# Performance work log

Hardware: AMD Instinct MI355X
Metric: run time of the kernel (lower is better)

Reference implementation:

```python
"""Hybrid bidirectional encoder trunk: DEPTH parallel-head-group layers + final RMSNorm.

Each layer:
  xn = RMSNorm(x)
  z  = xn @ w_in   (one combined projection; columns partitioned among head groups)
     -> [gMLP u | gMLP v | attn q | attn k | attn v | fourier channels]
  A: chunked spatial gating (gMLP): gelu, u * (W_s v + b) within chunks of 128 positions, 8 heads
  B: LongNet-style dilated attention, 16 heads, (window, dilation) in {(128,1),(512,4),(2048,16)},
     centred strided keys gathered per query, shared T5 relative bias, outputs combined by softmax denominators
  C: FNet-style Re(2-D DFT over (positions, group channels)) per channel group, then per-group linear map
  per-mixer RMSNorm (Hymba-style), concat over head groups, single output projection, residual add
  ConvFFN: RMSNorm, up-projection, centred depthwise conv (width 3), SiLU gate, down-projection, residual add
Input x: (BATCH, SEQ, D_MODEL) float32. Output: (BATCH, SEQ, D_MODEL).
"""
import jax, jax.numpy as jnp
from jax import lax
import numpy as np

D_MODEL = 2048
BATCH = 2
SEQ = 4096
DEPTH = 4

HEAD_DIM = 64
D_MIX = D_MODEL
GMLP_WIDTH = D_MIX // 4
ATTN_WIDTH = D_MIX // 2
FNET_WIDTH = D_MIX // 4
GMLP_HEADS = GMLP_WIDTH // HEAD_DIM
ATTN_HEADS = ATTN_WIDTH // HEAD_DIM
FNET_GROUPS = FNET_WIDTH // HEAD_DIM
CHUNK = 128
Q_BLOCK = 128
DILATED_PATTERNS = ((128, 1), (512, 4), (2048, 16))
REL_BUCKETS = 32
REL_MAX_DISTANCE = 1024
D_FF = 5632
CONV_WIDTH = 3
EPS = 1e-6
IN_WIDTH = 2 * GMLP_WIDTH + 3 * ATTN_WIDTH + FNET_WIDTH


def _rms_norm(x, g):
    xf = x.astype(jnp.float32)
    y = xf * lax.rsqrt(jnp.mean(xf * xf, axis=-1, keepdims=True) + EPS)
    return (y * g.astype(jnp.float32)).astype(x.dtype)


def _t5_bucket(rel):
    """Bidirectional T5 bucket of relative position rel = key_pos - query_pos (numpy, static)."""
    half = REL_BUCKETS // 2
    max_exact = half // 2
    n = np.abs(rel)
    nl = np.maximum(n, max_exact).astype(np.float32)
    large = max_exact + (np.log(nl / max_exact) / np.log(REL_MAX_DISTANCE / max_exact)
                         * (half - max_exact)).astype(np.int32)
    large = np.minimum(large, half - 1)
    b = np.where(n < max_exact, n, large) + (rel > 0).astype(np.int32) * half
    return b.astype(np.int32)


def _dilated_attention(q, k, v, rel_bias):
    """q,k,v: (B, S, H, hd). Each query attends to positions i + d*j, |d*j| <= window/2,
    for every (window, dilation) pattern; patterns merged by softmax-denominator weights."""
    bsz, seq, heads, hd = q.shape
    scale = hd ** -0.5
    patterns = []
    for window, dil in DILATED_PATTERNS:
        half = window // (2 * dil)
        offs = dil * np.arange(-half, half + 1, dtype=np.int32)
        bias = rel_bias[jnp.asarray(_t5_bucket(offs))].T.astype(jnp.float32)
        patterns.append((jnp.asarray(offs), bias))

    def block(i):
        start = i * Q_BLOCK
        qb = lax.dynamic_slice_in_dim(q, start, Q_BLOCK, axis=1)
        qpos = start + jnp.arange(Q_BLOCK, dtype=jnp.int32)
        outs, lses = [], []
        for offs, bias in patterns:
            idx = qpos[:, None] + offs[None, :]
            valid = (idx >= 0) & (idx < seq)
            idx = jnp.clip(idx, 0, seq - 1)
            kg = jnp.take(k, idx, axis=1)
            vg = jnp.take(v, idx, axis=1)
            logits = jnp.einsum('bqhd,bqkhd->bqhk', qb, kg).astype(jnp.float32) * scale
            logits = logits + bias[None, None]
            logits = jnp.where(valid[None, :, None, :], logits, -1e30)
            m = jnp.max(logits, axis=-1, keepdims=True)
            p = jnp.exp(logits - m)
            s = jnp.sum(p, axis=-1, keepdims=True)
            o = jnp.einsum('bqhk,bqkhd->bqhd', (p / s).astype(v.dtype), vg)
            outs.append(o.astype(jnp.float32))
            lses.append((m + jnp.log(s))[..., 0])
        w = jax.nn.softmax(jnp.stack(lses, axis=0), axis=0)
        out = jnp.sum(w[..., None] * jnp.stack(outs, axis=0), axis=0)
        return out.astype(q.dtype)

    ob = lax.map(block, jnp.arange(seq // Q_BLOCK))
    return jnp.transpose(ob, (1, 0, 2, 3, 4)).reshape(bsz, seq, heads * hd)


def _hybrid_layer(x, w_in, gmlp_ws, gmlp_b, fnet_w, mix_gain, w_out, norm_mix,
                  norm_ffn, ffn_up, ffn_conv_w, ffn_conv_b, ffn_down, rel_bias):
    bsz, seq, _ = x.shape
    xn = _rms_norm(x, norm_mix)
    z = xn @ w_in
    o1 = 2 * GMLP_WIDTH
    o2 = o1 + 3 * ATTN_WIDTH
    za, zq, zc = z[..., :o1], z[..., o1:o2], z[..., o2:]

    za = jax.nn.gelu(za, approximate=False)
    u, vg = za[..., :GMLP_WIDTH], za[..., GMLP_WIDTH:]
    vg = vg.reshape(bsz, seq // CHUNK, CHUNK, GMLP_HEADS, HEAD_DIM)
    gate = jnp.einsum('hij,bcjhd->bcihd', gmlp_ws, vg) + gmlp_b.T[None, None, :, :, None]
    a_out = u * gate.reshape(bsz, seq, GMLP_WIDTH)

    q = zq[..., :ATTN_WIDTH].reshape(bsz, seq, ATTN_HEADS, HEAD_DIM)
    k = zq[..., ATTN_WIDTH:2 * ATTN_WIDTH].reshape(bsz, seq, ATTN_HEADS, HEAD_DIM)
    v = zq[..., 2 * ATTN_WIDTH:].reshape(bsz, seq, ATTN_HEADS, HEAD_DIM)
    b_out = _dilated_attention(q, k, v, rel_bias)

    zc = zc.reshape(bsz, seq, FNET_GROUPS, HEAD_DIM).astype(jnp.float32)
    f = jnp.fft.fft2(zc, axes=(1, 3), norm='ortho').real.astype(x.dtype)
    c_out = jnp.einsum('bsgc,gce->bsge', f, fnet_w).reshape(bsz, seq, FNET_WIDTH)

    ga = mix_gain[:GMLP_WIDTH]
    gb = mix_gain[GMLP_WIDTH:GMLP_WIDTH + ATTN_WIDTH]
    gc = mix_gain[GMLP_WIDTH + ATTN_WIDTH:]
    mixed = jnp.concatenate([_rms_norm(a_out, ga), _rms_norm(b_out, gb), _rms_norm(c_out, gc)], axis=-1)
    x = x + mixed @ w_out

    hn = _rms_norm(x, norm_ffn)
    h = hn @ ffn_up
    hp = jnp.pad(h, ((0, 0), (1, 1), (0, 0)))
    h = hp[:, :-2] * ffn_conv_w[0] + hp[:, 1:-1] * ffn_conv_w[1] + hp[:, 2:] * ffn_conv_w[2] + ffn_conv_b
    g, up = h[..., :D_FF], h[..., D_FF:]
    x = x + (jax.nn.silu(g) * up) @ ffn_down
    return x


def setup_inputs(seed: int = 0) -> dict:
    key = jax.random.key(seed)
    ks = jax.random.split(key, 16)
    f32 = jnp.float32
    nrm = lambda k, shape, s: jax.random.normal(k, shape, f32) * s
    return {
        'x': nrm(ks[0], (BATCH, SEQ, D_MODEL), 1.0),
        'w_in': nrm(ks[1], (DEPTH, D_MODEL, IN_WIDTH), D_MODEL ** -0.5),
        'gmlp_ws': nrm(ks[2], (DEPTH, GMLP_HEADS, CHUNK, CHUNK), CHUNK ** -0.5),
        'gmlp_b': 1.0 + nrm(ks[3], (DEPTH, GMLP_HEADS, CHUNK), 0.01),
        'fnet_w': nrm(ks[4], (DEPTH, FNET_GROUPS, HEAD_DIM, HEAD_DIM), HEAD_DIM ** -0.5),
        'mix_gain': 1.0 + nrm(ks[5], (DEPTH, D_MIX), 0.01),
        'w_out': nrm(ks[6], (DEPTH, D_MIX, D_MODEL), D_MIX ** -0.5),
        'norm_mix': 1.0 + nrm(ks[7], (DEPTH, D_MODEL), 0.01),
        'norm_ffn': 1.0 + nrm(ks[8], (DEPTH, D_MODEL), 0.01),
        'ffn_up': nrm(ks[9], (DEPTH, D_MODEL, 2 * D_FF), D_MODEL ** -0.5),
        'ffn_conv_w': nrm(ks[10], (DEPTH, CONV_WIDTH, 2 * D_FF), CONV_WIDTH ** -0.5),
        'ffn_conv_b': nrm(ks[11], (DEPTH, 2 * D_FF), 0.01),
        'ffn_down': nrm(ks[12], (DEPTH, D_FF, D_MODEL), D_FF ** -0.5),
        'rel_bias': nrm(ks[13], (REL_BUCKETS, ATTN_HEADS), 0.5),
        'final_norm': 1.0 + nrm(ks[14], (D_MODEL,), 0.01),
    }


def reference(x, w_in, gmlp_ws, gmlp_b, fnet_w, mix_gain, w_out, norm_mix, norm_ffn,
              ffn_up, ffn_conv_w, ffn_conv_b, ffn_down, rel_bias, final_norm):
    for l in range(DEPTH):
        x = _hybrid_layer(x, w_in[l], gmlp_ws[l], gmlp_b[l], fnet_w[l], mix_gain[l], w_out[l],
                          norm_mix[l], norm_ffn[l], ffn_up[l], ffn_conv_w[l], ffn_conv_b[l],
                          ffn_down[l], rel_bias)
    return _rms_norm(x, final_norm)
```

## Files before the change

### kernel.hip

```cpp
#include <hip/hip_runtime.h>
#include <hip/hip_cooperative_groups.h>
#include <cstdio>
#include <cstdint>
namespace cg = cooperative_groups;

#ifndef ATT_NA
#define ATT_NA 8
#endif
#ifndef MK_PER_PHASE_LAUNCH
#define MK_PER_PHASE_LAUNCH 0
#endif

#define LAS __attribute__((address_space(3)))
typedef unsigned short bf16_t;
typedef short bf16x8 __attribute__((ext_vector_type(8)));
typedef short s16x4 __attribute__((ext_vector_type(4)));
typedef float f32x4 __attribute__((ext_vector_type(4)));
typedef float f32x2 __attribute__((ext_vector_type(2)));
typedef unsigned u32x4 __attribute__((ext_vector_type(4)));
typedef unsigned u32x2 __attribute__((ext_vector_type(2)));

constexpr int DM = 2048, SEQ = 4096, NTOK = 8192, DEPTH = 4;
constexpr int INW = 4608, ZW = 4096;
constexpr int DFF = 5632, DFF2 = 11264;
// ... 143 lines not shown
                    if (fr == 0) *(LAS f32x4*)(X + ((Bk * 2 + 0) * 2 + bj) * 128 + cl + 4 * n) = acc[ai][bj][0][n];
                    if (fr == 15) *(LAS f32x4*)(X + ((Bk * 2 + 1) * 2 + bj) * 128 + cl + 4 * n) = acc[ai][bj][3][n]; } }
        if (t < 256) { const int bj = t >> 7, c = t & 127; W[(0 * 2 + bj) * 128 + c] = wl[0]; W[(1 * 2 + bj) * 128 + c] = wl[1]; W[(2 * 2 + bj) * 128 + c] = wl[2]; W[(3 * 2 + bj) * 128 + c] = wl[3]; }
        asm volatile("s_waitcnt vmcnt(0) lgkmcnt(0)" ::: "memory"); __builtin_amdgcn_s_barrier(); asm volatile("" ::: "memory");
        const int j = u.flag;
        bf16_t* obase = (bf16_t*)u.O + cl;
#pragma unroll
        for (int n = 0; n < 2; ++n) {
            f32x4 wv[4][2];
#pragma unroll
            for (int k = 0; k < 4; ++k)
#pragma unroll
                for (int bj = 0; bj < 2; ++bj) wv[k][bj] = *(const LAS f32x4*)(W + (k * 2 + bj) * 128 + cl + 4 * n);
#pragma unroll
            for (int ai = 0; ai < 2; ++ai) { const int Bk = 2 * ai + wr;
#pragma unroll
                for (int m = 0; m < 4; ++m) {
                    const int r = 128 * ai + 64 * wr + 16 * m + fr, tb = 254 * j + r - 1;
                    f32x4 res[2];
#pragma unroll
                    for (int bj = 0; bj < 2; ++bj) {
                        const f32x4 cur = acc[ai][bj][m][n];
                        f32x4 pe, ne;
                        if (m > 0) { const f32x4 q = acc[ai][bj][m > 0 ? m - 1 : 0][n]; pe = (f32x4){dpp_ror1(q[0]), dpp_ror1(q[1]), dpp_ror1(q[2]), dpp_ror1(q[3])}; }
                        else pe = *(const LAS f32x4*)(X + (((Bk > 0 ? Bk - 1 : 0) * 2 + 1) * 2 + bj) * 128 + cl + 4 * n);
                        if (m < 3) { const f32x4 q = acc[ai][bj][m < 3 ? m + 1 : 3][n]; ne = (f32x4){dpp_rol1(q[0]), dpp_rol1(q[1]), dpp_rol1(q[2]), dpp_rol1(q[3])}; }
                        else ne = *(const LAS f32x4*)(X + (((Bk < 3 ? Bk + 1 : 3) * 2 + 0) * 2 + bj) * 128 + cl + 4 * n);
                        f32x4 pvv, nvv;
#pragma unroll
                        for (int e = 0; e < 4; ++e) {
                            float pv = __int_as_float(__builtin_amdgcn_update_dpp(__float_as_int(pe[e]), __float_as_int(cur[e]), 0x111, 0xf, 0xf, false));
                            float nv = __int_as_float(__builtin_amdgcn_update_dpp(__float_as_int(ne[e]), __float_as_int(cur[e]), 0x101, 0xf, 0xf, false));
                            if (ai == 0 && m == 0) pv = (tb == 0) ? 0.f : pv;
                            if (ai == 0 && m == 2) nv = (tb == SEQ - 1) ? 0.f : nv;
                            pvv[e] = pv; nvv[e] = nv; }
                        res[bj] = pvv * wv[0][bj] + (cur * wv[1][bj] + (nvv * wv[2][bj] + wv[3][bj]));
                    }
                    f32x4 y;
                    { const f32x4 G = res[0], t = G * -1.4426950408889634f;
                      f32x4 den; den[0] = __builtin_amdgcn_exp2f(t[0]); den[1] = __builtin_amdgcn_exp2f(t[1]); den[2] = __builtin_amdgcn_exp2f(t[2]); den[3] = __builtin_amdgcn_exp2f(t[3]);
                      den = den + 1.0f;
                      f32x4 rc; rc[0] = __builtin_amdgcn_rcpf(den[0]); rc[1] = __builtin_amdgcn_rcpf(den[1]); rc[2] = __builtin_amdgcn_rcpf(den[2]); rc[3] = __builtin_amdgcn_rcpf(den[3]);
                      y = (G * res[1]) * rc; }
                    u32x2 w; w.x = cvt_pk_bf16(y[0], y[1]); w.y = cvt_pk_bf16(y[2], y[3]);
                    if (r >= 1 && r <= 254 && tb < SEQ) *(u32x2*)(obase + (size_t)r * DFF + 4 * n) = w;
                } }
        }
    }
};

template <class Epi, class Sched>
__device__ __forceinline__ void gemm_phase(LAS unsigned char* lds, const int K, const int lda, const int ldb, const Sched& S, const Epi& E, const int bhalf_rows = 128) {
    const int tid = opaque_tid(), wid = __builtin_amdgcn_readfirstlane(tid >> 6), lane = tid & 63, wr = wid >> 2, wc = wid & 3, fr = lane & 15, fq = lane >> 4;
    const int nt = K / BK;
    unsigned voffA[2], voffB[2];
#pragma unroll
    for (int i = 0; i < 2; ++i) { int R, C; stage_rc(tid * 16 + i * 8192, R, C); const int Rb = Epi::PERM ? ((R & ~31) + perm32(R & 31)) : R;
        voffA[i] = (unsigned)(R * lda + C) * 2u; voffB[i] = (unsigned)(Rb * ldb + C) * 2u; }
    const size_t kstep = (size_t)(BK * 2);
    const size_t hstepA = (size_t)HALF * lda * 2, hstepB = (size_t)bhalf_rows * ldb * 2;
    const unsigned ldsw = (unsigned)wid * 1024u;
    const int aoff = lds_byte(wr * 64 + fr, fq * 8), boff = lds_byte(wc * 32 + fr, fq * 8);
#define PG8_SA(b, h) (((b) * 2 + (h)) * HTB)
#define PG8_SB(b, h) ((4 + (b) * 2 + (h)) * HTB)
#define PG8_STAGE(bufoff, gbase, voff) do { _Pragma("unroll") for (int _i = 0; _i < 2; ++_i) \
        __builtin_amdgcn_global_load_lds((const unsigned*)((const char*)(gbase) + (voff)[_i]), (LAS unsigned*)(lds + (bufoff) + ldsw + _i * 8192), 16, 0, 0); } while (0)
#define PG8_LDA(dst, b, h) do { _Pragma("unroll") for (int m = 0; m < 4; ++m) _Pragma("unroll") for (int k = 0; k < 2; ++k) dst[m][k] = *(const LAS bf16x8*)(lds + PG8_SA(b, h) + aoff + m * 2048 + k * 1024); } while (0)
#define PG8_LDB(dst, b, h) do { _Pragma("unroll") for (int n = 0; n < 2; ++n) _Pragma("unroll") for (int k = 0; k < 2; ++k) dst[n][k] = *(const LAS bf16x8*)(lds + PG8_SB(b, h) + boff + n * 2048 + k * 1024); } while (0)
#define PG8_MMA(ai, bj, At, Bt) do { __builtin_amdgcn_s_setprio(1); _Pragma("unroll") for (int m = 0; m < 4; ++m) _Pragma("unroll") for (int n = 0; n < 2; ++n) _Pragma("unroll") for (int k = 0; k < 2; ++k) \
        acc[ai][bj][m][n] = __builtin_amdgcn_mfma_f32_16x16x32_bf16(Bt[n][k], At[m][k], acc[ai][bj][m][n], 0, 0, 0); __builtin_amdgcn_s_setprio(0); } while (0)
#define PG8_WAIT_V(n) asm volatile("s_waitcnt vmcnt(" #n ")" ::: "memory")
#define PG8_WAIT_L(n) asm volatile("s_waitcnt lgkmcnt(" #n ")" ::: "memory")
#define PG8_BAR __builtin_amdgcn_s_barrier()
#define PG8_SCHED __builtin_amdgcn_sched_barrier(0)
    Unit cur, nxt; int ui = 0;
    if (!S.next(0, cur)) return;
    f32x4 acc[2][2][4][2];
#pragma unroll
    for (int a = 0; a < 2; ++a)
#pragma unroll
        for (int b = 0; b < 2; ++b)
#pragma unroll
            for (int m = 0; m < 4; ++m)
#pragma unroll
                for (int n = 0; n < 2; ++n) acc[a][b][m][n] = (f32x4){0.f, 0.f, 0.f, 0.f};
    bf16x8 At[4][2], B0[2][2], B1[2][2];
    const char* cA = cur.A; const char* cB = cur.B;
    PG8_STAGE(PG8_SB(0, 0), cB, voffB); PG8_STAGE(PG8_SB(0, 1), cB + hstepB, voffB); PG8_STAGE(PG8_SA(0, 0), cA, voffA); PG8_STAGE(PG8_SA(0, 1), cA + hstepA, voffA);
    if (wr == 1) PG8_BAR;
    PG8_WAIT_V(2); PG8_BAR;
    PG8_STAGE(PG8_SB(1, 0), cB + kstep, voffB); PG8_STAGE(PG8_SA(1, 0), cA + kstep, voffA); PG8_STAGE(PG8_SB(1, 1), cB + hstepB + kstep, voffB);
    PG8_WAIT_V(6); PG8_BAR;
    for (;;) {
        const bool has_next = S.next(ui + 1, nxt);
        const char* nA = has_next ? nxt.A : cA; const char* nB = has_next ? nxt.B : cB;
        for (int t = 0; t < nt; t += 2) {
            const bool last = (t == nt - 2);
            const char* a1 = cA + (size_t)(t + 1) * kstep;
            const char* a2 = last ? nA : cA + (size_t)(t + 2) * kstep; const char* b2 = last ? nB : cB + (size_t)(t + 2) * kstep;
            const char* a3 = a2 + kstep; const char* b3 = b2 + kstep;
            PG8_LDB(B0, 0, 0); PG8_LDB(B1, 0, 1); PG8_SCHED; PG8_LDA(At, 0, 0); PG8_STAGE(PG8_SA(1, 1), a1 + hstepA, voffA);
            PG8_WAIT_V(8); PG8_WAIT_L(0); PG8_BAR; PG8_MMA(0, 0, At, B0); PG8_MMA(0, 1, At, B1); PG8_BAR; PG8_SCHED;
            PG8_LDA(At, 0, 1); PG8_STAGE(PG8_SB(0, 0), b2, voffB); PG8_STAGE(PG8_SB(0, 1), b2 + hstepB, voffB); PG8_STAGE(PG8_SA(0, 0), a2, voffA);
            PG8_WAIT_V(8); PG8_WAIT_L(0); PG8_BAR; PG8_MMA(1, 0, At, B0); PG8_MMA(1, 1, At, B1); PG8_BAR; PG8_SCHED;
            PG8_LDB(B0, 1, 0); PG8_LDB(B1, 1, 1); PG8_SCHED; PG8_LDA(At, 1, 0); PG8_STAGE(PG8_SA(0, 1), a2 + hstepA, voffA);
            PG8_WAIT_V(8); PG8_WAIT_L(0); PG8_BAR; PG8_MMA(0, 0, At, B0); PG8_MMA(0, 1, At, B1); PG8_BAR; PG8_SCHED;
            PG8_LDA(At, 1, 1); PG8_STAGE(PG8_SB(1, 0), b3, voffB); PG8_STAGE(PG8_SB(1, 1), b3 + hstepB, voffB); PG8_STAGE(PG8_SA(1, 0), a3, voffA);
            PG8_WAIT_V(8); PG8_WAIT_L(0); PG8_BAR; PG8_MMA(1, 0, At, B0); PG8_MMA(1, 1, At, B1); PG8_BAR; PG8_SCHED;
        }
        if (wr == 0) PG8_BAR;
        E(acc, cur, wr, wc, fr, fq);
        if (!has_next) break;
#pragma unroll
        for (int a = 0; a < 2; ++a)
#pragma unroll
            for (int b = 0; b < 2; ++b)
#pragma unroll
                for (int m = 0; m < 4; ++m)
#pragma unroll
                    for (int n = 0; n < 2; ++n) acc[a][b][m][n] = (f32x4){0.f, 0.f, 0.f, 0.f};
        cur = nxt; cA = nA; cB = nB; ++ui;
        if (wr == 1) PG8_BAR;
    }
    PG8_WAIT_V(0);
    PG8_BAR;
#undef PG8_SA
#undef PG8_SB
#undef PG8_STAGE
#undef PG8_LDA
#undef PG8_LDB
#undef PG8_MMA
#undef PG8_WAIT_V
#undef PG8_WAIT_L
#undef PG8_BAR
#undef PG8_SCHED
}
}

struct Sched {
    int kind, G, c;
    const char* A0; const char* B0; char* O0; const float* R0;
    const char* A1; const char* B1; char* O1;
    int nM, nN, K;
    int r32;
    __device__ __forceinline__ static void order(int wgid, int nwg, int nM, int nN, int& pm, int& pn) {
        { const int q = nwg / 8, r = nwg % 8, xcd = wgid % 8, off = wgid / 8; wgid = (xcd < r ? xcd * (q + 1) : r * (q + 1) + (xcd - r) * q) + off; }
        const int nig = 8 * nN, gid = wgid / nig, fm = gid * 8, gsz = (nM - fm) < 8 ? (nM - fm) : 8;
        pm = fm + ((wgid % nig) % gsz); pn = (wgid % nig) / gsz;
    }
    __device__ __forceinline__ bool next(int i, pg8::Unit& u) const {
        const int L = i * G + c;
        if (kind == 0) {
            if (L < 512) { int pm, pn; order(L, 512, 32, 16, pm, pn);
                u.A = A0 + (size_t)pm * 256 * DM * 2; u.B = B0 + (size_t)pn * 256 * DM * 2; u.O = O0 + ((size_t)pm * 256 * ZW + pn * 256) * 2; u.R = nullptr; u.ldc = ZW; u.flag = 0; return true; }
            const int L1 = L - 512; if (L1 >= 128) return false;
            int pm, pn; order(L1, 128, 4, 32, pm, pn);
            u.A = A1 + (size_t)pm * 256 * DM * 2; u.B = B1 + (size_t)pn * 256 * DM * 2;
            u.O = O1 + ((size_t)(pn >> 4) * 512 * 8192 + (size_t)(pm & 1) * 256 * 8192 + (size_t)(pm >> 1) * 4096 + (size_t)(pn & 15) * 256) * 2;
            u.R = nullptr; u.ldc = 8192; u.flag = 0; return true;
        } else if (kind == 2) {
            if (L >= 128) return false;
            const int xcd = L & 7, j = L >> 3, ks = xcd & 3, pm = (xcd >> 2) * 4 + (j & 3), pn = j >> 2;
            u.A = A0 + ((size_t)pm * 256 * 8192 + (size_t)ks * 2048) * 2; u.B = B0 + ((size_t)pn * 256 * 8192 + (size_t)ks * 2048) * 2;
            u.O = O0 + ((((size_t)ks * 2 + (pn >> 1)) * 2048 + (size_t)pm * 256) * 512 + (size_t)(pn & 1) * 256) * 2; u.R = nullptr; u.ldc = 512; u.flag = 0; return true;
        } else if (kind == 3) {
            if (L >= nM * nN) return false;
            int pm, pn; order(L, nM * nN, nM, nN, pm, pn);
            u.A = A0 + (size_t)pm * 256 * K * 2; u.B = B0 + (size_t)pn * 256 * K * 2; u.O = O0 + ((size_t)pm * 256 * DM + pn * 256) * 2; u.R = (const float*)((const char*)R0 + ((size_t)pm * 256 * DM + pn * 256) * (r32 ? 4 : 2)); u.ldc = DM; u.flag = r32; return true;
        } else if (kind == 5) {
            if (L >= 34 * 44) return false;
            int pm, pn; order(L, 34 * 44, 34, 44, pm, pn);
            const int b = pm / 17, j = pm % 17; const long row0 = (long)b * SEQ + 254 * j - 1;
            u.A = A0 + row0 * DM * 2; u.B = B0 + (size_t)pn * 128 * DM * 2; u.O = O0 + (row0 * DFF + pn * 128) * 2; u.R = R0 + pn * 128; u.ldc = DFF; u.flag = j; return true;
        } else {
            if (L >= nM * nN) return false;
            int pm, pn; order(L, nM * nN, nM, nN, pm, pn);
            u.A = A0 + (size_t)pm * 256 * K * 2; u.B = B0 + (size_t)pn * 256 * K * 2; u.O = O0 + ((size_t)pm * 256 * DFF2 + pn * 256) * 2; u.R = nullptr; u.ldc = DFF2; u.flag = 0; return true;
        }
    }
};


#define XB_TMO      128
#define XB_XCNT(j)  (256  + 64 * (j))
#define XB_XSUB(j)  (1280 + 64 * (j))
#define XB_XGEN(j)  (2304 + 64 * (j))
#define XB_TOP      3328
#define XB_TOPGEN   3392
#define XCD_BAR_WORDS 3456
#define XB_SPIN_CAP (1u << 22)
__device__ __forceinline__ unsigned xb_ld(unsigned* p)              { return __hip_atomic_load(p, __ATOMIC_RELAXED, __HIP_MEMORY_SCOPE_AGENT); }
__device__ __forceinline__ unsigned xb_add(unsigned* p, unsigned v) { return __hip_atomic_fetch_add(p, v, __ATOMIC_RELAXED, __HIP_MEMORY_SCOPE_AGENT); }
__device__ __forceinline__ unsigned xb_xcc_id() { return (unsigned)__builtin_amdgcn_s_getreg((3 << 11) | 20) & 0xFu; }
#define XB_SPIN(cond, bar) do { unsigned _sp = 0; while (cond) { __builtin_amdgcn_s_sleep(1); \
    if ((++_sp & 255u) == 0u) { if (xb_ld(&(bar)[XB_TMO])) break; if (_sp > XB_SPIN_CAP) { atomicAdd(&(bar)[XB_TMO], 1u); break; } } } } while (0)
struct XcdBarrier { unsigned* bar; unsigned x; volatile LAS unsigned* st; };
__device__ __forceinline__ XcdBarrier xcd_barrier_post(unsigned* bar, volatile LAS unsigned* st) {
    XcdBarrier b; b.bar = bar; b.x = xb_xcc_id(); b.st = st;
    if (threadIdx.x == 0) (void)xb_add(&bar[XB_XCNT(b.x)], 1u);
    return b;
}
__device__ __forceinline__ void xcd_barrier_complete(unsigned* bar, unsigned x, unsigned& nloc, unsigned& nx) {
    const unsigned G = gridDim.x * gridDim.y * gridDim.z;
    unsigned sum, cnt, mine, sp = 0u;
    for (;;) {
        sum = 0u; cnt = 0u; mine = 0u;
#pragma unroll
        for (unsigned j = 0; j < 16; ++j) { const unsigned c = xb_ld(&bar[XB_XCNT(j)]); sum += c; cnt += (c > 0u) ? 1u : 0u; mine = (j == x) ? c : mine; }
        if (sum == G) break;
        __builtin_amdgcn_s_sleep(1);
        if ((++sp & 255u) == 0u) { if (xb_ld(&bar[XB_TMO])) break; if (sp > XB_SPIN_CAP) { atomicAdd(&bar[XB_TMO], 1u); break; } }
    }
    nloc = mine > 0u ? mine : 1u; nx = cnt > 0u ? cnt : 1u;
}
__device__ __forceinline__ void xcd_barrier(const XcdBarrier& b) {
    asm volatile("s_waitcnt vmcnt(0)" ::: "memory");
    __syncthreads();
    if (threadIdx.x == 0) {
        unsigned* bar = b.bar;
        __builtin_amdgcn_s_waitcnt(0);
        unsigned nloc = b.st[0], nx = b.st[1];
        if (nloc == 0u) { xcd_barrier_complete(bar, b.x, nloc, nx); b.st[0] = nloc; b.st[1] = nx; }
        const unsigned old = xb_add(&bar[XB_XSUB(b.x)], 1u);
        const unsigned gen = old / nloc;
        if (old + 1u == (gen + 1u) * nloc) {
            __builtin_amdgcn_fence(__ATOMIC_RELEASE, "agent");
            asm volatile("s_waitcnt vmcnt(0)" ::: "memory");
            const unsigned og = xb_add(&bar[XB_TOP], 1u);
            const unsigned tg = og / nx;
            if (og + 1u == (tg + 1u) * nx) xb_add(&bar[XB_TOPGEN], 1u);
            else XB_SPIN(xb_ld(&bar[XB_TOPGEN]) == tg, bar);
            __builtin_amdgcn_fence(__ATOMIC_ACQUIRE, "agent");
            xb_add(&bar[XB_XGEN(b.x)], 1u);
            asm volatile("s_waitcnt vmcnt(0)" ::: "memory");
        } else {
            XB_SPIN(xb_ld(&bar[XB_XGEN(b.x)]) == gen, bar);
            __builtin_amdgcn_fence(__ATOMIC_ACQUIRE, "agent");
            asm volatile("s_waitcnt vmcnt(0)" ::: "memory");
        }
    }
    __syncthreads();
}

struct Params {
    const float* x; const float* w_in; const float* gmlp_ws; const float* gmlp_b; const float* fnet_w; const float* mix_gain; const float* w_out; const float* norm_mix;
    const float* norm_ffn; const float* ffn_up; const float* conv_w; const float* conv_b; const float* ffn_down; const float* rel_bias; const float* final_norm;
    float* out; unsigned char* ws; int ph_lo, ph_hi;
};

__device__ __forceinline__ void transpose_item(const float* W, int ldw, int K, bf16_t* WT, int nblk, LAS float* scr, int item, int lane) {
    const int kb = item / nblk, nb = item % nblk, k0 = 64 * kb, n0 = 64 * nb;
    f32x4 v[16];
#pragma unroll
    for (int i = 0; i < 16; ++i) v[i] = *(const f32x4*)(W + (size_t)(k0 + (lane >> 4) + 4 * i) * ldw + n0 + (lane & 15) * 4);
#pragma unroll
    for (int i = 0; i < 16; ++i) { LAS float* d = scr + ((lane >> 4) + 4 * i) * 65 + (lane & 15) * 4; d[0] = v[i][0]; d[1] = v[i][1]; d[2] = v[i][2]; d[3] = v[i][3]; }
    LDS_WAIT();
    const int c = lane & 7;
#pragma unroll
    for (int j = 0; j < 8; ++j) { const int n = (lane >> 3) + 8 * j; const LAS float* s = scr + (8 * c) * 65 + n;
        u32x4 o; o.x = pk2(s[0 * 65], s[1 * 65]); o.y = pk2(s[2 * 65], s[3 * 65]); o.z = pk2(s[4 * 65], s[5 * 65]); o.w = pk2(s[6 * 65], s[7 * 65]);
        *(u32x4*)(WT + (size_t)(n0 + n) * K + k0 + 8 * c) = o; }
    LDS_WAIT();
}

__device__ __forceinline__ int t5_bucket(int rel) {
    const int n = rel < 0 ? -rel : rel; int b;
    if (n < 8) b = n; else { const float v = logf((float)n / 8.0f) / logf(128.0f) * 8.0f; int lg = 8 + (int)v; b = lg < 15 ? lg : 15; }
    return b + (rel > 0 ? 16 : 0);
}

constexpr int TI_IN = (DM / 64) * (ZW / 64), TI_OUT = (DM / 64) * (DM / 64), TI_UP = (DM / 64) * (DFF2 / 64), TI_DN = (DFF / 64) * (DM / 64), TI_L = TI_IN + TI_OUT + TI_UP + TI_DN;
constexpr int TI_DEFER = 9472;
__device__ __forceinline__ void transpose_range(const Params& p, LAS unsigned char* lds, int l, int lo, int hi, int gw, int NGW, int wave, int lane) {
    unsigned char* ws = p.ws; LAS float* scr = (LAS float*)(lds + wave * 16640);
    for (int it = lo + gw; it < hi; it += NGW) {
        int r = it;
        if (r < TI_IN) { transpose_item(p.w_in + (size_t)l * DM * INW, INW, DM, (bf16_t*)(ws + WS_WIN + l * SZ_WIN), ZW / 64, scr, r, lane); continue; } r -= TI_IN;
        if (r < TI_OUT) { transpose_item(p.w_out + (size_t)l * DM * DM, DM, DM, (bf16_t*)(ws + WS_WOUT + l * SZ_WOUT), DM / 64, scr, r, lane); continue; } r -= TI_OUT;
        if (r < TI_UP) { transpose_item(p.ffn_up + (size_t)l * DM * DFF2, DFF2, DM, (bf16_t*)(ws + WS_WUP + l * SZ_WUP), DFF2 / 64, scr, r, lane); continue; } r -= TI_UP;
        transpose_item(p.ffn_down + (size_t)l * DFF * DM, DM, DFF, (bf16_t*)(ws + WS_WDN + l * SZ_WDN), DM / 64, scr, r, lane);
    }
}

__device__ __forceinline__ void phase_prep(const Params& p, LAS unsigned char* lds) {
    const int tid = opaque_tid(), lane = tid & 63, wave = tid >> 6; const int bid = opaque_bid();
    unsigned char* ws = p.ws;
    {
        const int gw = bid * NWAVES + wave, NGW = gridDim.x * NWAVES; const bool defer = (gridDim.x == 256);
        for (int l = 0; l < (defer ? 1 : DEPTH); ++l) transpose_range(p, lds, l, 0, defer ? TI_IN : TI_L, gw, NGW, wave, lane);
    }
    __syncthreads();
    {
        LAS float* ctab = (LAS float*)lds;
        LAS float* Mf = (LAS float*)(lds + 1024);
        if (tid < 64) ctab[tid] = cospif((float)tid * (1.0f / 32.0f));
        for (int grp = bid; grp < DEPTH * 2 * 8 * 4; grp += gridDim.x) {
            const int l = grp >> 6, part = (grp >> 5) & 1, g = (grp >> 2) & 7, kc4 = grp & 3;
            __syncthreads();
            const float* fw = p.fnet_w + ((size_t)l * 8 + g) * 64 * 64;
            LAS float* FW = (LAS float*)(lds + 1024 + 16384);
            { const f32x4 f0 = *(const f32x4*)(fw + tid * 8), f1 = *(const f32x4*)(fw + tid * 8 + 4); *(LAS f32x4*)(FW + tid * 8) = f0; *(LAS f32x4*)(FW + tid * 8 + 4) = f1; }
            __syncthreads();
            for (int idx = tid; idx < 4096; idx += NTHREADS) { const int c = idx >> 6, e = idx & 63; float a = 0.f;
#pragma unroll 8
                for (int m = 0; m < 64; ++m) { const int ti = (c * m - (part ? 16 : 0)) & 63; a += ctab[ti] * FW[m * 64 + e]; }
                Mf[idx] = a * (1.0f / 512.0f); }
            __syncthreads();
#pragma unroll 1
            for (int kci = 0; kci < 4; ++kci) { const int kc = kc4 * 4 + kci; asm volatile("" ::: "memory");
            const int k = kc * 128 + (tid & 127), eg = tid >> 7;
            const float* row = p.w_in + ((size_t)l * DM + k) * INW + ZW + g * 64;
            float a[16];
#pragma unroll
            for (int j = 0; j < 16; ++j) a[j] = 0.f;
            f32x4 rw[16];
#pragma unroll
            for (int c4 = 0; c4 < 16; ++c4) rw[c4] = *(const f32x4*)(row + 4 * c4);
#pragma unroll
            for (int c4 = 0; c4 < 16; ++c4)
#pragma unroll
                for (int cc = 0; cc < 4; ++cc) { const float wv = rw[c4][cc]; const LAS f32x4* mp = (const LAS f32x4*)(Mf + (4 * c4 + cc) * 64 + eg * 16);
#pragma unroll
                    for (int j4 = 0; j4 < 4; ++j4) { const f32x4 mv = mp[j4]; a[4 * j4 + 0] += wv * mv[0]; a[4 * j4 + 1] += wv * mv[1]; a[4 * j4 + 2] += wv * mv[2]; a[4 * j4 + 3] += wv * mv[3]; } }
            bf16_t* wt = (bf16_t*)(ws + WS_WF + l * SZ_WF);
#pragma unroll
            for (int j = 0; j < 16; ++j) wt[(size_t)(part * 512 + g * 64 + eg * 16 + j) * DM + k] = (bf16_t)f2bf(a[j]);
            }
        }
    }
    {
        bf16_t* dft = (bf16_t*)(ws + WS_DFT);
        LAS float* ct = (LAS float*)(lds + 65536);
        __syncthreads();
        for (int i = tid; i < 4096; i += NTHREADS) ct[i] = cospif((float)i * (1.0f / 2048.0f));
        __syncthreads();
        const int gt = bid * NTHREADS + tid, NGT = gridDim.x * NTHREADS;
        for (int it = gt; it < 2048 * 1024; it += NGT) {
            const int k = it >> 10, s0 = (it & 1023) * 8, part = s0 >> 12, sb = s0 & 4095, sh = part ? 1024 : 0;
            float v[8];
#pragma unroll
            for (int j = 0; j < 8; ++j) v[j] = ct[(k * (sb + j) - sh) & 4095];
            u32x4 o; o.x = pk2(v[0], v[1]); o.y = pk2(v[2], v[3]); o.z = pk2(v[4], v[5]); o.w = pk2(v[6], v[7]);
            *(u32x4*)(dft + (size_t)k * 8192 + s0) = o;
        }
        __syncthreads();
    }
    {
        float* tab = (float*)(ws + WS_TAB);
        const int gt = bid * NTHREADS + tid;
        if (gt < 16 * 3 * 129) { const int h = gt / 387, r = gt % 387, pp = r / 129, j = r % 129 - 64; const int d = pp == 0 ? 1 : (pp == 1 ? 4 : 16);
            tab[(h * 3 + pp) * 132 + j + 64] = p.rel_bias[t5_bucket(d * j) * 16 + h]; }
    }
}

template <bool OUT_F32, bool IN_BF16>
__device__ __forceinline__ void phase_rmsnorm(const void* Xv, const float* gain, void* out) {
    const float* X = (const float*)Xv; const bf16_t* Xb = (const bf16_t*)Xv;
    const int tid = opaque_tid(), lane = tid & 63, wave = tid >> 6; const int bid = opaque_bid();
    const int gw = bid * NWAVES + wave, NGW = gridDim.x * NWAVES;
    f32x4 g[8];
#pragma unroll
    for (int j = 0; j < 8; ++j) g[j] = *(const f32x4*)(gain + 4 * lane + 256 * j);
    constexpr int RPT = 4;
    for (int m0 = gw; m0 < NTOK; m0 += RPT * NGW) {
        f32x4 v[RPT][8]; u32x2 t[RPT][8];
#pragma unroll
        for (int r = 0; r < RPT; ++r) { const int mr = m0 + r * NGW, mc = mr < NTOK ? mr : m0;
#pragma unroll
            for (int j = 0; j < 8; ++j) { if (IN_BF16) t[r][j] = ((const u32x2*)(Xb + (size_t)mc * DM) + lane)[64 * j]; else v[r][j] = ((const f32x4*)(X + (size_t)mc * DM) + lane)[64 * j]; } }
        float rs[RPT];
#pragma unroll
        for (int r = 0; r < RPT; ++r) { float sq = 0.f;
#pragma unroll
            for (int j = 0; j < 8; ++j) { if (IN_BF16) v[r][j] = (f32x4){bflo(t[r][j].x), bfhi(t[r][j].x), bflo(t[r][j].y), bfhi(t[r][j].y)};
                sq += (v[r][j].x * v[r][j].x + v[r][j].y * v[r][j].y) + (v[r][j].z * v[r][j].z + v[r][j].w * v[r][j].w); }
            rs[r] = 1.0f / sqrtf(wave_sum(sq) * (1.0f / DM) + EPS); }
#pragma unroll
        for (int r = 0; r < RPT; ++r) { const int m = m0 + r * NGW; if (m >= NTOK) continue;
            if (OUT_F32) { f32x4* o = (f32x4*)((float*)out + (size_t)m * DM) + lane;
#pragma unroll
                for (int j = 0; j < 8; ++j) o[64 * j] = v[r][j] * rs[r] * g[j];
            } else { u32x2* o = (u32x2*)((bf16_t*)out + (size_t)m * DM) + lane;
#pragma unroll
                for (int j = 0; j < 8; ++j) { const f32x4 y = v[r][j] * rs[r] * g[j]; u32x2 w; w.x = pk2(y.x, y.y); w.y = pk2(y.z, y.w); o[64 * j] = w; } } }
    }
}

constexpr int VROW = 144;
__device__ __forceinline__ s16x4 tr_read(const LAS unsigned char* p) { return __builtin_bit_cast(s16x4, __builtin_amdgcn_ds_read_tr16_b64_v4i16((LAS s16x4*)p)); }

__device__ __forceinline__ void phase_gmlp(const Params& p, int l, LAS unsigned char* lds) {
    const int tid = opaque_tid(), lane = tid & 63, wave = tid >> 6, fr = lane & 15, g = lane >> 4; const int bid = opaque_bid();
    const bf16_t* Z = (const bf16_t*)(p.ws + WS_Z); bf16_t* AO = (bf16_t*)(p.ws + WS_AO);
    const bool deal = (gridDim.x == 256);
    for (int ui = 0; ui < (deal ? (bid >= 128 ? 4 : 0) : (512 - bid + (int)gridDim.x - 1) / (int)gridDim.x); ++ui) { const int unit = deal ? (bid - 128) + 128 * ui : bid + ui * (int)gridDim.x; if (unit >= 512) break;
        const int h = unit & 7, ch = (unit >> 3) & 31, b = unit >> 8;
        const size_t row0 = (size_t)b * SEQ + ch * 128;
        u32x4 vch[2];
#pragma unroll
        for (int i = 0; i < 2; ++i) { const int cidx = tid + i * NTHREADS, r = cidx >> 3, c8 = cidx & 7; vch[i] = *(const u32x4*)(Z + (row0 + r) * ZW + 512 + h * 64 + c8 * 8); }
        const float* wsr = p.gmlp_ws + (((size_t)l * 8 + h) * 128 + wave * 16 + fr) * 128 + 8 * g;
        f32x4 a0[4], a1[4];
#pragma unroll
        for (int ks = 0; ks < 4; ++ks) { a0[ks] = *(const f32x4*)(wsr + 32 * ks); a1[ks] = *(const f32x4*)(wsr + 32 * ks + 4); }
        const f32x4 bias4 = *(const f32x4*)(p.gmlp_b + ((size_t)l * 8 + h) * 128 + wave * 16 + 4 * g);
        bf16_t uraw[4][4];
#pragma unroll
        for (int dt = 0; dt < 4; ++dt)
#pragma unroll
            for (int e = 0; e < 4; ++e) uraw[dt][e] = Z[(row0 + wave * 16 + 4 * g + e) * ZW + h * 64 + 16 * dt + fr];
        __syncthreads();
#pragma unroll
        for (int i = 0; i < 2; ++i) { const int cidx = tid + i * NTHREADS, r = cidx >> 3, c8 = cidx & 7;
            float t8[8]; unpack8(vch[i], t8);
            const f32x2 g0 = pg8::gelu_pk((f32x2){t8[0], t8[1]}), g1 = pg8::gelu_pk((f32x2){t8[2], t8[3]}), g2 = pg8::gelu_pk((f32x2){t8[4], t8[5]}), g3 = pg8::gelu_pk((f32x2){t8[6], t8[7]});
            u32x4 w; w.x = pk2(g0.x, g0.y); w.y = pk2(g1.x, g1.y); w.z = pk2(g2.x, g2.y); w.w = pk2(g3.x, g3.y);
            *(LAS u32x4*)(lds + r * VROW + c8 * 16) = w; }
        __syncthreads();
        bf16x8 af[4];
#pragma unroll
        for (int ks = 0; ks < 4; ++ks) { u32x4 w; w.x = pk2(a0[ks].x, a0[ks].y); w.y = pk2(a0[ks].z, a0[ks].w); w.z = pk2(a1[ks].x, a1[ks].y); w.w = pk2(a1[ks].z, a1[ks].w); af[ks] = __builtin_bit_cast(bf16x8, w); }
        const int q = (lane & 15) >> 2, pp = lane & 3;
        float ug[4][4];
#pragma unroll
        for (int dt = 0; dt < 4; ++dt) { const f32x2 a = pg8::gelu_pk((f32x2){bflo((unsigned)uraw[dt][0]), bflo((unsigned)uraw[dt][1])}), b2 = pg8::gelu_pk((f32x2){bflo((unsigned)uraw[dt][2]), bflo((unsigned)uraw[dt][3])});
            ug[dt][0] = a.x; ug[dt][1] = a.y; ug[dt][2] = b2.x; ug[dt][3] = b2.y; }
#pragma unroll
        for (int dt = 0; dt < 4; ++dt) {
            f32x4 acc = (f32x4){0.f, 0.f, 0.f, 0.f};
#pragma unroll
            for (int ks = 0; ks < 4; ++ks) {
                const LAS unsigned char* base = lds + (32 * ks + 8 * g + q) * VROW + (16 * dt + 4 * pp) * 2;
                const s16x4 lo = tr_read(base), hi = tr_read(base + 4 * VROW);
                const bf16x8 bfr = (bf16x8){lo[0], lo[1], lo[2], lo[3], hi[0], hi[1], hi[2], hi[3]};
                acc = __builtin_amdgcn_mfma_f32_16x16x32_bf16(af[ks], bfr, acc, 0, 0, 0);
            }
#pragma unroll
            for (int e = 0; e < 4; ++e) { const size_t tok = row0 + wave * 16 + 4 * g + e; const int col = h * 64 + 16 * dt + fr;
                const float uu = ug[dt][e];
                AO[tok * 512 + col] = (bf16_t)f2bf(uu * (acc[e] + bias4[e])); }
        }
    }
}

constexpr int ATT_TILE = 272 * VROW;
__device__ __forceinline__ void phase_attn(const Params& p, LAS unsigned char* lds) {
    const int tid = opaque_tid(), lane = tid & 63, wave = tid >> 6, qi = lane & 15, g = lane >> 4; const int bid = opaque_bid();
    const bf16_t* Z = (const bf16_t*)(p.ws + WS_Z); bf16_t* BO = (bf16_t*)(p.ws + WS_BO); float* LSE = (float*)(p.ws + WS_LSE);
    const float* TAB = (const float*)(p.ws + WS_TAB);
    LAS unsigned char* kl = lds; LAS unsigned char* vl = lds + ATT_TILE; LAS float* tabl = (LAS float*)(lds + 2 * ATT_TILE);
    constexpr float L2E = 1.4426950408889634f;
    constexpr int NJOB = 3072;
    __syncthreads();
    if (tid < 288) { const int which = tid / 144, off = tid % 144; unsigned z0; asm volatile("v_mov_b32 %0, 0" : "=v"(z0)); *(LAS u32x4*)(lds + which * ATT_TILE + 256 * VROW + off * 16) = (u32x4){z0, z0, z0, z0}; }
    u32x4 pre[8]; bf16x8 qpre[2]; float tabv = 0.f; unsigned okm = 0u;
#define ATT_DECODE(j, pp_, b_, h_, cls_, T_, lg_) do { pp_ = (j) >> 10; const int r_ = (j) & 1023, bh_ = r_ >> 5, rr_ = r_ & 31; lg_ = 2 * pp_; b_ = bh_ >> 4; h_ = bh_ & 15; cls_ = rr_ >> (5 - lg_); T_ = rr_ & ((32 >> lg_) - 1); } while (0)
#define ATT_PREFETCH(j) do { int pp_, b_, h_, cls_, T_, lg_; ATT_DECODE(j, pp_, b_, h_, cls_, T_, lg_); const bf16_t* Zb = Z + (size_t)b_ * SEQ * ZW + h_ * 64; const int Sd = SEQ >> lg_; okm = 0u; \
        _Pragma("unroll") for (int i = 0; i < 8; ++i) { const int idx = tid + 512 * (i & 3), row = idx >> 3, ch = idx & 7, u = 128 * T_ - 64 + row; const bool ok = (u >= 0) && (u < Sd); const int pos = cls_ + ((ok ? u : 0) << lg_); \
            okm |= ok ? (1u << i) : 0u; pre[i] = *(const u32x4*)(Zb + (size_t)pos * ZW + 2048 + (i >> 2) * 1024 + ch * 8); } \
        { const int qpos = cls_ + ((128 * T_ + 16 * wave + qi) << lg_); const bf16_t* qp = Zb + (size_t)qpos * ZW + 1024 + 16 * g; qpre[0] = *(const bf16x8*)qp; qpre[1] = *(const bf16x8*)(qp + 8); } \
        tabv = TAB[(h_ * 3 + pp_) * 132 + ((tid >= 16 && tid < 145) ? tid - 16 : 0)]; } while (0)
    const bool deal = (gridDim.x == 256);
    const int n_mine = deal ? (bid < 128 ? ATT_NA : 24 - ATT_NA) : (bid < NJOB ? (NJOB - bid + (int)gridDim.x - 1) / (int)gridDim.x : 0);
    const int vb = ((bid & 127) & 7) * 16 + ((bid & 127) >> 3);
#define ATT_JOB(idx) (deal ? (bid < 128 ? (idx) * 128 + vb : 128 * ATT_NA + (idx) * 128 + vb) : (bid + (idx) * (int)gridDim.x))
    if (n_mine > 0) ATT_PREFETCH(ATT_JOB(0));
    for (int jidx = 0; jidx < n_mine; ++jidx) { const int job = ATT_JOB(jidx);
        int pp, b, h, cls, T, lg; ATT_DECODE(job, pp, b, h, cls, T, lg);
        __syncthreads();
#pragma unroll
        for (int i = 0; i < 8; ++i) { const int idx = tid + 512 * (i & 3), row = idx >> 3, ch = idx & 7; *(LAS u32x4*)(lds + (i >> 2) * ATT_TILE + row * VROW + ch * 16) = ((okm >> i) & 1u) ? pre[i] : (u32x4){0u, 0u, 0u, 0u}; }
        if (tid < 160) tabl[tid] = (tid >= 16 && tid < 145) ? tabv * L2E : 0.f;
        const bf16x8 q0 = qpre[0], q1 = qpre[1];
        __syncthreads();
        if (jidx + 1 < n_mine) ATT_PREFETCH(ATT_JOB(jidx + 1));
        const int rowbase = 16 * wave, Sd = SEQ >> lg;
        f32x4 s[9];
        const LAS float* tb = tabl + (16 + 4 * g - qi);
        float tv[9][4];
        {
            bf16x8 kfr[9][2];
#define ATT_KLD(t) do { const LAS unsigned char* kp = kl + (rowbase + 16 * (t) + qi) * VROW + 32 * g; kfr[t][0] = *(const LAS bf16x8*)kp; kfr[t][1] = *(const LAS bf16x8*)(kp + 16); } while (0)
            ATT_KLD(0); ATT_KLD(1); ATT_KLD(2);
            __builtin_amdgcn_sched_barrier(0);
#pragma unroll
            for (int t = 0; t < 9; ++t) {
                if (t + 3 < 9) ATT_KLD(t + 3);
#pragma unroll
                for (int e = 0; e < 4; ++e) tv[t][e] = tb[16 * t + e];
                f32x4 a = (f32x4){0.f, 0.f, 0.f, 0.f};
                a = __builtin_amdgcn_mfma_f32_16x16x32_bf16(kfr[t][0], q0, a, 0, 0, 0); a = __builtin_amdgcn_mfma_f32_16x16x32_bf16(kfr[t][1], q1, a, 0, 0, 0); s[t] = a;
                __builtin_amdgcn_sched_barrier(0);
            }
#undef ATT_KLD
        }
        const int q4 = (lane & 15) >> 2, p4 = lane & 3;
        s16x4 vlo[2][4], vhi[2][4];
#define ATT_VLD(kb, slot) do { _Pragma("unroll") for (int dt = 0; dt < 4; ++dt) { const LAS unsigned char* base = vl + (rowbase + 32 * (kb) + 4 * g + q4) * VROW + (16 * p4 + 4 * dt) * 2; \
            vlo[slot][dt] = tr_read(base); vhi[slot][dt] = tr_read(base + 16 * VROW); } } while (0)
        ATT_VLD(0, 0);
        __builtin_amdgcn_sched_barrier(0);
        float mx = -1e30f;
        const int ukey0 = 128 * T - 64 + rowbase + 4 * g;
#pragma unroll
        for (int t = 0; t < 9; ++t)
#pragma unroll
            for (int e = 0; e < 4; ++e) {
                bool valid = (unsigned)(ukey0 + 16 * t + e) < (unsigned)Sd;
                if (t == 0) valid = valid && (4 * g + e >= qi);
                if (t == 8) valid = valid && (4 * g + e <= qi);
                const float xr = s[t][e] * (0.125f * L2E) + tv[t][e];
                const float xv = valid ? xr : -1e30f; s[t][e] = xv; mx = fmaxf(mx, xv); }
        mx = fmaxf(mx, __shfl_xor(mx, 16)); mx = fmaxf(mx, __shfl_xor(mx, 32));
        float lsum = 0.f;
#pragma unroll
        for (int t = 0; t < 9; ++t)
#pragma unroll
            for (int e = 0; e < 4; ++e) { const float pv = __builtin_amdgcn_exp2f(s[t][e] - mx); s[t][e] = pv; lsum += pv; }
        lsum += __shfl_xor(lsum, 16); lsum += __shfl_xor(lsum, 32);
        f32x4 o[4];
#pragma unroll
        for (int dt = 0; dt < 4; ++dt) o[dt] = (f32x4){0.f, 0.f, 0.f, 0.f};
        __builtin_amdgcn_sched_barrier(0);
#pragma unroll
        for (int kb = 0; kb < 5; ++kb) {
            if (kb + 1 < 5) ATT_VLD(kb + 1, (kb + 1) & 1);
            u32x4 pw; pw.x = pk2(s[2 * kb][0], s[2 * kb][1]); pw.y = pk2(s[2 * kb][2], s[2 * kb][3]);
            if (kb < 4) { pw.z = pk2(s[2 * kb + 1][0], s[2 * kb + 1][1]); pw.w = pk2(s[2 * kb + 1][2], s[2 * kb + 1][3]); } else { pw.z = 0u; pw.w = 0u; }
            const bf16x8 pf = __builtin_bit_cast(bf16x8, pw);
#pragma unroll
            for (int dt = 0; dt < 4; ++dt) {
                const s16x4 lo = vlo[kb & 1][dt], hi = vhi[kb & 1][dt];
                const bf16x8 vf = (bf16x8){lo[0], lo[1], lo[2], lo[3], hi[0], hi[1], hi[2], hi[3]};
                o[dt] = __builtin_amdgcn_mfma_f32_16x16x32_bf16(vf, pf, o[dt], 0, 0, 0);
            }
            __builtin_amdgcn_sched_barrier(0);
        }
#undef ATT_VLD
        const float inv = 1.0f / lsum;
        u32x4 w0, w1;
        w0.x = pk2(o[0][0] * inv, o[0][1] * inv); w0.y = pk2(o[0][2] * inv, o[0][3] * inv); w0.z = pk2(o[1][0] * inv, o[1][1] * inv); w0.w = pk2(o[1][2] * inv, o[1][3] * inv);
        w1.x = pk2(o[2][0] * inv, o[2][1] * inv); w1.y = pk2(o[2][2] * inv, o[2][3] * inv); w1.z = pk2(o[3][0] * inv, o[3][1] * inv); w1.w = pk2(o[3][2] * inv, o[3][3] * inv);
        const size_t tok = (size_t)b * SEQ + cls + ((128 * T + 16 * wave + qi) << lg);
        bf16_t* op = BO + ((size_t)pp * NTOK + tok) * 1024 + h * 64 + 16 * g;
        *(u32x4*)op = w0; *(u32x4*)(op + 8) = w1;
        if (g == 0) LSE[((size_t)pp * NTOK + tok) * 16 + h] = mx + __builtin_amdgcn_logf(lsum);
    }
#undef ATT_DECODE
#undef ATT_PREFETCH
#undef ATT_JOB
}

__device__ __forceinline__ void phase_r2048(const Params& p) {
    const int tid = opaque_tid(), lane = tid & 63, wave = tid >> 6; const int bid = opaque_bid();
    const bf16_t* T = (const bf16_t*)(p.ws + WS_T); float* R = (float*)(p.ws + WS_R2048);
    const bool deal = (gridDim.x == 256);
    const int gw = deal ? (bid - 128) * NWAVES + wave : bid * NWAVES + wave, NGW = deal ? 128 * NWAVES : (int)gridDim.x * NWAVES;
    if (deal && bid < 128) return;
    for (int job = gw; job < 1024; job += NGW) {
        const u32x4* tp = (const u32x4*)(T + (size_t)job * 8192) + lane; float acc = 0.f;
#pragma unroll
        for (int j = 0; j < 8; ++j) { float v[8]; unpack8(tp[64 * j], v); acc += ((v[0] - v[1]) + (v[2] - v[3])) + ((v[4] - v[5]) + (v[6] - v[7])); }
        acc = wave_sum(acc);
        if (lane == 0) R[job] = acc;
    }
}

__device__ __forceinline__ void phase_mixnorm(const Params& p, int l) {
    const int tid = opaque_tid(), lane = tid & 63, wave = tid >> 6; const int bid = opaque_bid();
    const int gw = bid * NWAVES + wave, NGW = gridDim.x * NWAVES;
    const bf16_t* __restrict__ AO = (const bf16_t*)(p.ws + WS_AO); const bf16_t* __restrict__ BO = (const bf16_t*)(p.ws + WS_BO); const float* __restrict__ CP = (const float*)(p.ws + WS_CP);
    bf16_t* __restrict__ MIX = (bf16_t*)(p.ws + WS_MIX);
    const float* __restrict__ gn = p.mix_gain + (size_t)l * DM;
#pragma unroll 4
    for (int m = gw; m < NTOK; m += NGW) {
        float a[8], bb[16], c[8];
        { const u32x4 w = *(const u32x4*)(AO + (size_t)m * 512 + lane * 8); a[0] = bflo(w.x); a[1] = bfhi(w.x); a[2] = bflo(w.y); a[3] = bfhi(w.y); a[4] = bflo(w.z); a[5] = bfhi(w.z); a[6] = bflo(w.w); a[7] = bfhi(w.w); }
        { const float* __restrict__ LSE = (const float*)(p.ws + WS_LSE); const int head = lane >> 2;
            const float l0 = LSE[((size_t)0 * NTOK + m) * 16 + head], l1 = LSE[((size_t)1 * NTOK + m) * 16 + head], l2 = LSE[((size_t)2 * NTOK + m) * 16 + head];
            const float lm = fmaxf(l0, fmaxf(l1, l2)); float wp[3] = {__builtin_amdgcn_exp2f(l0 - lm), __builtin_amdgcn_exp2f(l1 - lm), __builtin_amdgcn_exp2f(l2 - lm)};
            const float wi = 1.0f / (wp[0] + wp[1] + wp[2]);
#pragma unroll
            for (int j = 0; j < 16; ++j) bb[j] = 0.f;
#pragma unroll
            for (int pp = 0; pp < 3; ++pp) { const float wgt = wp[pp] * wi;
#pragma unroll
                for (int i = 0; i < 2; ++i) { const u32x4 w = *(const u32x4*)(BO + ((size_t)pp * NTOK + m) * 1024 + lane * 16 + i * 8); float t8[8]; unpack8(w, t8);
#pragma unroll
                    for (int j = 0; j < 8; ++j) bb[8 * i + j] += wgt * t8[j]; } } }
#pragma unroll
        for (int j = 0; j < 8; ++j) c[j] = 0.f;
        { const int b = m >> 12, k = m & 4095, kk = k < 2048 ? k : 4096 - k; const float sg = k < 2048 ? -1.0f : 1.0f;
// ... 138 lines not shown
```

Before: 3.780 ms.

## Fuse gMLP GELU into the projection GEMM epilogue and widen RMSNorm vector accesses

The GEMM scheduler now sets a flag on the first four column tiles of the input projection (the gMLP u/v columns), presumably so the epilogue applies GELU there. The gMLP phase then reads already-activated u and v values instead of computing GELU itself. Separately, the RMSNorm phase switches to 8 contiguous elements per lane with 128-bit loads and stores. This removes redundant activation work from the gMLP phase and may improve memory access efficiency. It relies on the epilogue flag handling being defined in code not shown here.

```diff
diff --git a/kernel.hip b/kernel.hip
--- a/kernel.hip
+++ b/kernel.hip
@@ -319,7 +319,7 @@
         const int L = i * G + c;
         if (kind == 0) {
             if (L < 512) { int pm, pn; order(L, 512, 32, 16, pm, pn);
-                u.A = A0 + (size_t)pm * 256 * DM * 2; u.B = B0 + (size_t)pn * 256 * DM * 2; u.O = O0 + ((size_t)pm * 256 * ZW + pn * 256) * 2; u.R = nullptr; u.ldc = ZW; u.flag = 0; return true; }
+                u.A = A0 + (size_t)pm * 256 * DM * 2; u.B = B0 + (size_t)pn * 256 * DM * 2; u.O = O0 + ((size_t)pm * 256 * ZW + pn * 256) * 2; u.R = nullptr; u.ldc = ZW; u.flag = (pn < 4) ? 1 : 0; return true; }
             const int L1 = L - 512; if (L1 >= 128) return false;
             int pm, pn; order(L1, 128, 4, 32, pm, pn);
             u.A = A1 + (size_t)pm * 256 * DM * 2; u.B = B1 + (size_t)pn * 256 * DM * 2;
@@ -526,31 +526,31 @@
     const float* X = (const float*)Xv; const bf16_t* Xb = (const bf16_t*)Xv;
     const int tid = opaque_tid(), lane = tid & 63, wave = tid >> 6; const int bid = opaque_bid();
     const int gw = bid * NWAVES + wave, NGW = gridDim.x * NWAVES;
-    f32x4 g[8];
-#pragma unroll
-    for (int j = 0; j < 8; ++j) g[j] = *(const f32x4*)(gain + 4 * lane + 256 * j);
+    f32x4 g[4][2];
+#pragma unroll
+    for (int j = 0; j < 4; ++j) { g[j][0] = *(const f32x4*)(gain + 8 * lane + 512 * j); g[j][1] = *(const f32x4*)(gain + 8 * lane + 512 * j + 4); }
     constexpr int RPT = 4;
     for (int m0 = gw; m0 < NTOK; m0 += RPT * NGW) {
-        f32x4 v[RPT][8]; u32x2 t[RPT][8];
+        f32x4 v[RPT][4][2]; u32x4 t[RPT][4];
 #pragma unroll
         for (int r = 0; r < RPT; ++r) { const int mr = m0 + r * NGW, mc = mr < NTOK ? mr : m0;
 #pragma unroll
-            for (int j = 0; j < 8; ++j) { if (IN_BF16) t[r][j] = ((const u32x2*)(Xb + (size_t)mc * DM) + lane)[64 * j]; else v[r][j] = ((const f32x4*)(X + (size_t)mc * DM) + lane)[64 * j]; } }
+            for (int j = 0; j < 4; ++j) { if (IN_BF16) t[r][j] = *(const u32x4*)(Xb + (size_t)mc * DM + 8 * lane + 512 * j);
+                else { v[r][j][0] = *(const f32x4*)(X + (size_t)mc * DM + 8 * lane + 512 * j); v[r][j][1] = *(const f32x4*)(X + (size_t)mc * DM + 8 * lane + 512 * j + 4); } } }
         float rs[RPT];
 #pragma unroll
         for (int r = 0; r < RPT; ++r) { float sq = 0.f;
 #pragma unroll
-            for (int j = 0; j < 8; ++j) { if (IN_BF16) v[r][j] = (f32x4){bflo(t[r][j].x), bfhi(t[r][j].x), bflo(t[r][j].y), bfhi(t[r][j].y)};
-                sq += (v[r][j].x * v[r][j].x + v[r][j].y * v[r][j].y) + (v[r][j].z * v[r][j].z + v[r][j].w * v[r][j].w); }
+            for (int j = 0; j < 4; ++j) { if (IN_BF16) { const u32x4 q = t[r][j]; v[r][j][0] = (f32x4){bflo(q.x), bfhi(q.x), bflo(q.y), bfhi(q.y)}; v[r][j][1] = (f32x4){bflo(q.z), bfhi(q.z), bflo(q.w), bfhi(q.w)}; }
+#pragma unroll
+                for (int h = 0; h < 2; ++h) { const f32x4 a = v[r][j][h]; sq += (a.x * a.x + a.y * a.y) + (a.z * a.z + a.w * a.w); } }
             rs[r] = 1.0f / sqrtf(wave_sum(sq) * (1.0f / DM) + EPS); }
 #pragma unroll
         for (int r = 0; r < RPT; ++r) { const int m = m0 + r * NGW; if (m >= NTOK) continue;
-            if (OUT_F32) { f32x4* o = (f32x4*)((float*)out + (size_t)m * DM) + lane;
-#pragma unroll
-                for (int j = 0; j < 8; ++j) o[64 * j] = v[r][j] * rs[r] * g[j];
-            } else { u32x2* o = (u32x2*)((bf16_t*)out + (size_t)m * DM) + lane;
-#pragma unroll
-                for (int j = 0; j < 8; ++j) { const f32x4 y = v[r][j] * rs[r] * g[j]; u32x2 w; w.x = pk2(y.x, y.y); w.y = pk2(y.z, y.w); o[64 * j] = w; } } }
+#pragma unroll
+            for (int j = 0; j < 4; ++j) { const f32x4 y0 = v[r][j][0] * rs[r] * g[j][0], y1 = v[r][j][1] * rs[r] * g[j][1];
+                if (OUT_F32) { float* o = (float*)out + (size_t)m * DM + 8 * lane + 512 * j; *(f32x4*)o = y0; *(f32x4*)(o + 4) = y1; }
+                else { u32x4 w; w.x = pk2(y0.x, y0.y); w.y = pk2(y0.z, y0.w); w.z = pk2(y1.x, y1.y); w.w = pk2(y1.z, y1.w); *(u32x4*)((bf16_t*)out + (size_t)m * DM + 8 * lane + 512 * j) = w; } } }
     }
 }
 
@@ -579,20 +579,12 @@
             for (int e = 0; e < 4; ++e) uraw[dt][e] = Z[(row0 + wave * 16 + 4 * g + e) * ZW + h * 64 + 16 * dt + fr];
         __syncthreads();
 #pragma unroll
-        for (int i = 0; i < 2; ++i) { const int cidx = tid + i * NTHREADS, r = cidx >> 3, c8 = cidx & 7;
-            float t8[8]; unpack8(vch[i], t8);
-            const f32x2 g0 = pg8::gelu_pk((f32x2){t8[0], t8[1]}), g1 = pg8::gelu_pk((f32x2){t8[2], t8[3]}), g2 = pg8::gelu_pk((f32x2){t8[4], t8[5]}), g3 = pg8::gelu_pk((f32x2){t8[6], t8[7]});
-            u32x4 w; w.x = pk2(g0.x, g0.y); w.y = pk2(g1.x, g1.y); w.z = pk2(g2.x, g2.y); w.w = pk2(g3.x, g3.y);
-            *(LAS u32x4*)(lds + r * VROW + c8 * 16) = w; }
+        for (int i = 0; i < 2; ++i) { const int cidx = tid + i * NTHREADS, r = cidx >> 3, c8 = cidx & 7; *(LAS u32x4*)(lds + r * VROW + c8 * 16) = vch[i]; }
         __syncthreads();
         bf16x8 af[4];
 #pragma unroll
         for (int ks = 0; ks < 4; ++ks) { u32x4 w; w.x = pk2(a0[ks].x, a0[ks].y); w.y = pk2(a0[ks].z, a0[ks].w); w.z = pk2(a1[ks].x, a1[ks].y); w.w = pk2(a1[ks].z, a1[ks].w); af[ks] = __builtin_bit_cast(bf16x8, w); }
         const int q = (lane & 15) >> 2, pp = lane & 3;
-        float ug[4][4];
-#pragma unroll
-        for (int dt = 0; dt < 4; ++dt) { const f32x2 a = pg8::gelu_pk((f32x2){bflo((unsigned)uraw[dt][0]), bflo((unsigned)uraw[dt][1])}), b2 = pg8::gelu_pk((f32x2){bflo((unsigned)uraw[dt][2]), bflo((unsigned)uraw[dt][3])});
-            ug[dt][0] = a.x; ug[dt][1] = a.y; ug[dt][2] = b2.x; ug[dt][3] = b2.y; }
 #pragma unroll
         for (int dt = 0; dt < 4; ++dt) {
             f32x4 acc = (f32x4){0.f, 0.f, 0.f, 0.f};
@@ -605,7 +597,7 @@
             }
 #pragma unroll
             for (int e = 0; e < 4; ++e) { const size_t tok = row0 + wave * 16 + 4 * g + e; const int col = h * 64 + 16 * dt + fr;
-                const float uu = ug[dt][e];
+                const float uu = bflo((unsigned)uraw[dt][e]);
                 AO[tok * 512 + col] = (bf16_t)f2bf(uu * (acc[e] + bias4[e])); }
         }
     }
```

Result: no change. 3.734 ms (-1.2%).
